# Kernel tuning notes

Hardware: AMD Instinct MI355X
Metric: run time of the kernel (lower is better)

The kernel has to match this reference:

```python
"""One layer of a hybrid autoregressive decoder trunk with parallel head groups.

Inputs:
  x         (BATCH, SEQ, D_MODEL) float32   residual stream
  mem       (BATCH, 256, D_MODEL) float32   fixed memory tokens
  positions (BATCH, SEQ) int32              token positions (rotary)
  per-layer parameters stacked with a leading DEPTH axis.
Output:
  (BATCH, SEQ, D_MODEL) float32

Per layer:
  h = x + W_out[ concat( DiffAttn(group A), StickBreaking(group B) ) ]  on RMSNorm(x),
      with one combined input projection W_in whose columns are partitioned
      among the groups (q/k/v of each mixer).
  h = h + CrossAttn(RMSNorm(h), RMSNorm(mem))   (4 heads)
  h = h + SquaredReLU-MLP(RMSNorm(h))
Final RMSNorm after the stack.
"""
import math
import jax, jax.numpy as jnp
from jax import lax

D_MODEL = 1024
BATCH = 1
SEQ = 16384
DEPTH = 1

MEM_LEN = 256
HEAD_DIM = 64
MIX_WIDTH = D_MODEL
DA_WIDTH = MIX_WIDTH // 2
SB_WIDTH = MIX_WIDTH - DA_WIDTH
DA_HEADS = DA_WIDTH // (2 * HEAD_DIM)
DA_V = 2 * HEAD_DIM
SB_HEADS = SB_WIDTH // HEAD_DIM
DA_Q_COLS = DA_HEADS * 2 * HEAD_DIM
DA_K_COLS = DA_HEADS * 2 * HEAD_DIM
DA_V_COLS = DA_HEADS * DA_V
SB_COLS = SB_HEADS * HEAD_DIM
IN_COLS = DA_Q_COLS + DA_K_COLS + DA_V_COLS + 3 * SB_COLS
ROT_DIM = HEAD_DIM // 4
ROPE_THETA = 500000.0
X_HEADS = 4
X_HEAD_DIM = D_MODEL // X_HEADS
D_FF = 4 * D_MODEL
Q_BLOCK = 128
EPS = 1e-6


def rms_norm(x, g):
    xf = x.astype(jnp.float32)
    y = xf * lax.rsqrt(jnp.mean(xf * xf, axis=-1, keepdims=True) + EPS)
    return (y * g.astype(jnp.float32)).astype(x.dtype)


def rope_tables(positions, dtype):
    inv_freq = ROPE_THETA ** (-jnp.arange(0, ROT_DIM, 2, dtype=jnp.float32) / ROT_DIM)
    ang = positions.astype(jnp.float32)[..., None] * inv_freq
    return jnp.cos(ang).astype(dtype), jnp.sin(ang).astype(dtype)


def apply_partial_rope(x, cos, sin):
    extra = x.ndim - 3
    c = cos.reshape(cos.shape[:2] + (1,) * extra + cos.shape[-1:])
    s = sin.reshape(sin.shape[:2] + (1,) * extra + sin.shape[-1:])
    half = ROT_DIM // 2
    x1, x2, xp = x[..., :half], x[..., half:ROT_DIM], x[..., ROT_DIM:]
    return jnp.concatenate([x1 * c - x2 * s, x2 * c + x1 * s, xp], axis=-1)


def diff_attention(q, k, v, lam, g_subln, lam_init):
    B, S, H = q.shape[0], q.shape[1], q.shape[2]
    nb = S // Q_BLOCK
    scale = 1.0 / math.sqrt(HEAD_DIM)
    kh = k.transpose(0, 2, 3, 1, 4)
    vh = v.transpose(0, 2, 1, 3).astype(jnp.float32)
    qb = q.transpose(0, 2, 3, 1, 4).reshape(B, H, 2, nb, Q_BLOCK, HEAD_DIM)
    qb = jnp.moveaxis(qb, 3, 0)
    qidx = jnp.arange(S, dtype=jnp.int32).reshape(nb, Q_BLOCK)
    kidx = jnp.arange(S, dtype=jnp.int32)

    def block(args):
        qblk, qi = args
        s = jnp.einsum('bhcqd,bhckd->bhcqk', qblk, kh).astype(jnp.float32) * scale
        mask = kidx[None, :] <= qi[:, None]
        p = jax.nn.softmax(jnp.where(mask, s, -jnp.inf), axis=-1)
        w = p[:, :, 0] - lam * p[:, :, 1]
        return jnp.einsum('bhqk,bhkv->bhqv', w, vh)

    o = lax.map(block, (qb, qidx))
    o = o.transpose(1, 0, 3, 2, 4).reshape(B, S, H, DA_V)
    o = rms_norm(o, g_subln) * (1.0 - lam_init)
    return o.reshape(B, S, H * DA_V)


def stick_breaking_attention(q, k, v):
    B, S, H = q.shape[0], q.shape[1], q.shape[2]
    nb = S // Q_BLOCK
    scale = 1.0 / math.sqrt(HEAD_DIM)
    kh = k.transpose(0, 2, 1, 3)
    vh = v.transpose(0, 2, 1, 3).astype(jnp.float32)
    qb = q.transpose(0, 2, 1, 3).reshape(B, H, nb, Q_BLOCK, HEAD_DIM)
    qb = jnp.moveaxis(qb, 2, 0)
    qidx = jnp.arange(S, dtype=jnp.int32).reshape(nb, Q_BLOCK)
    kidx = jnp.arange(S, dtype=jnp.int32)

    def block(args):
        qblk, qi = args
        z = jnp.einsum('bhqd,bhkd->bhqk', qblk, kh).astype(jnp.float32) * scale
        strict = kidx[None, :] < qi[:, None]
        log_beta = jax.nn.log_sigmoid(z)
        log_1mb = jnp.where(strict, jax.nn.log_sigmoid(-z), 0.0)
        between = lax.cumsum(log_1mb, axis=3, reverse=True) - log_1mb
        a = jnp.exp(jnp.where(strict, log_beta + between, -jnp.inf))
        return jnp.einsum('bhqk,bhkd->bhqd', a, vh)

    o = lax.map(block, (qb, qidx))
    return o.transpose(1, 0, 3, 2, 4).reshape(B, S, H * HEAD_DIM)


def cross_attention(h, memn, w_xq, w_xkv, w_xo):
    B, S, _ = h.shape
    q = (h @ w_xq).reshape(B, S, X_HEADS, X_HEAD_DIM)
    kv = memn @ w_xkv
    k = kv[..., :D_MODEL].reshape(B, MEM_LEN, X_HEADS, X_HEAD_DIM)
    v = kv[..., D_MODEL:].reshape(B, MEM_LEN, X_HEADS, X_HEAD_DIM).astype(jnp.float32)
    s = jnp.einsum('bqhd,bkhd->bhqk', q, k).astype(jnp.float32) / math.sqrt(X_HEAD_DIM)
    p = jax.nn.softmax(s, axis=-1)
    o = jnp.einsum('bhqk,bkhd->bqhd', p, v).reshape(B, S, D_MODEL).astype(h.dtype)
    return o @ w_xo


def setup_inputs(seed: int = 0) -> dict:
    key = jax.random.key(seed)
    ks = jax.random.split(key, 24)
    f32 = jnp.float32

    def w(k, shape, fan_in):
        return jax.random.normal(k, shape, f32) * (fan_in ** -0.5)

    def gain(k, shape):
        return 1.0 + 0.02 * jax.random.normal(k, shape, f32)

    L = DEPTH
    return {
        "x": jax.random.normal(ks[0], (BATCH, SEQ, D_MODEL), f32),
        "mem": jax.random.normal(ks[1], (BATCH, MEM_LEN, D_MODEL), f32),
        "positions": jnp.broadcast_to(jnp.arange(SEQ, dtype=jnp.int32), (BATCH, SEQ)),
        "g_mix": gain(ks[2], (L, D_MODEL)),
        "w_in": w(ks[3], (L, D_MODEL, IN_COLS), D_MODEL),
        "lambda_q1": 0.1 * jax.random.normal(ks[4], (L, HEAD_DIM), f32),
        "lambda_k1": 0.1 * jax.random.normal(ks[5], (L, HEAD_DIM), f32),
        "lambda_q2": 0.1 * jax.random.normal(ks[6], (L, HEAD_DIM), f32),
        "lambda_k2": 0.1 * jax.random.normal(ks[7], (L, HEAD_DIM), f32),
        "g_subln": gain(ks[8], (L, DA_V)),
        "w_out": w(ks[9], (L, MIX_WIDTH, D_MODEL), MIX_WIDTH),
        "g_cross": gain(ks[10], (L, D_MODEL)),
        "g_mem": gain(ks[11], (L, D_MODEL)),
        "w_xq": w(ks[12], (L, D_MODEL, D_MODEL), D_MODEL),
        "w_xkv": w(ks[13], (L, D_MODEL, 2 * D_MODEL), D_MODEL),
        "w_xo": w(ks[14], (L, D_MODEL, D_MODEL), D_MODEL),
        "g_mlp": gain(ks[15], (L, D_MODEL)),
        "w_up": w(ks[16], (L, D_MODEL, D_FF), D_MODEL),
        "w_down": w(ks[17], (L, D_FF, D_MODEL), D_FF),
        "g_final": gain(ks[18], (D_MODEL,)),
    }


def reference(x, mem, positions, g_mix, w_in, lambda_q1, lambda_k1, lambda_q2, lambda_k2,
              g_subln, w_out, g_cross, g_mem, w_xq, w_xkv, w_xo, g_mlp, w_up, w_down,
              g_final):
    B, S, _ = x.shape
    cos, sin = rope_tables(positions, x.dtype)
    h = x
    for l in range(DEPTH):
        lam_init = 0.8 - 0.6 * math.exp(-0.3 * l)
        u = rms_norm(h, g_mix[l]) @ w_in[l]
        o0 = 0
        qa = u[..., o0:o0 + DA_Q_COLS].reshape(B, S, DA_HEADS, 2, HEAD_DIM); o0 += DA_Q_COLS
        ka = u[..., o0:o0 + DA_K_COLS].reshape(B, S, DA_HEADS, 2, HEAD_DIM); o0 += DA_K_COLS
        va = u[..., o0:o0 + DA_V_COLS].reshape(B, S, DA_HEADS, DA_V); o0 += DA_V_COLS
        qs = u[..., o0:o0 + SB_COLS].reshape(B, S, SB_HEADS, HEAD_DIM); o0 += SB_COLS
        ksb = u[..., o0:o0 + SB_COLS].reshape(B, S, SB_HEADS, HEAD_DIM); o0 += SB_COLS
        vs = u[..., o0:o0 + SB_COLS].reshape(B, S, SB_HEADS, HEAD_DIM)
        qa = apply_partial_rope(qa, cos, sin)
        ka = apply_partial_rope(ka, cos, sin)
        lam = (jnp.exp(jnp.sum(lambda_q1[l].astype(jnp.float32) * lambda_k1[l].astype(jnp.float32)))
               - jnp.exp(jnp.sum(lambda_q2[l].astype(jnp.float32) * lambda_k2[l].astype(jnp.float32)))
               + lam_init)
        ya = diff_attention(qa, ka, va, lam, g_subln[l], lam_init)
        yb = stick_breaking_attention(qs, ksb, vs)
        y = jnp.concatenate([ya.astype(h.dtype), yb.astype(h.dtype)], axis=-1)
        h = h + y @ w_out[l]
        h = h + cross_attention(rms_norm(h, g_cross[l]), rms_norm(mem, g_mem[l]),
                                w_xq[l], w_xkv[l], w_xo[l])
        a = jnp.square(jax.nn.relu(rms_norm(h, g_mlp[l]) @ w_up[l]))
        h = h + a @ w_down[l]
    return rms_norm(h, g_final)
```

## Files before the change

### kernel.hip

```cpp
#include <hip/hip_runtime.h>
#include <hip/hip_cooperative_groups.h>
#include <cstdio>
#include <cstdint>
namespace cg = cooperative_groups;
namespace pg8 {
#define PG8_LAS __attribute__((address_space(3)))
typedef unsigned short bf16_t;
typedef short bf16x8 __attribute__((ext_vector_type(8)));
typedef float f32x4 __attribute__((ext_vector_type(4)));
typedef unsigned u32x4 __attribute__((ext_vector_type(4)));
constexpr int BM = 256, BK = 64, HALF = 128, HTB = HALF * BK * 2  , STAGE_BYTES = 8 * HTB, NXCD = 8, WGM = 8;

__host__ __device__ __forceinline__ int lds_byte(int r, int c) { const int st = (r >> 4) * 2 + (c >> 5), rr = r & 15, cc = c & 31, ob = rr * 64 + cc * 2; return st * 1024 + (ob ^ (((ob >> 9) & 1) << 5)); }
__host__ __device__ __forceinline__ void stage_rc(int b, int& R, int& C) { const int st = b / 1024, sb = b % 1024, swz = sb ^ (((sb >> 9) & 1) << 5); R = (st >> 1) * 16 + swz / 64; C = (st & 1) * 32 + (swz % 64) / 2; }
__host__ __device__ __forceinline__ int perm32(int rho) { const int n = rho >> 4, i = rho & 15; return 8 * (i >> 2) + 4 * n + (i & 3); }

struct Unit { int pm, pn; };
struct Gemm { const bf16_t* A; const bf16_t* Bt; int M, N, K, lda, ldb; };

struct StaticOrder {
    int nM, nN, nwg, G, c;
    __host__ __device__ void init(int M, int N, int G_, int c_) { nM = M / BM; nN = N / BM; nwg = nM * nN; G = G_; c = c_; }
    __host__ __device__ bool next(int i, Unit& u) const {
        const long L = (long)i * G + c; if (L >= nwg) return false;
// ... 145 lines not shown
constexpr size_t WS_SSQ1 = 0, WS_SSQ2 = 65536, WS_SSQ3 = 131072, WS_ROPE = 262144;
constexpr size_t WS_MEMN = 1536 * 1024, WS_KV = 2 * MiB, WS_BAR = 3 * MiB, BAR_BYTES = 16384;
constexpr size_t WS_WIN = 4 * MiB, WS_WOUT = 10 * MiB, WS_WXQ = 12 * MiB, WS_WXKV = 14 * MiB, WS_WXO = 18 * MiB, WS_WUP = 20 * MiB, WS_WDN = 28 * MiB, WS_WQK = 36 * MiB, WS_WVO = 38 * MiB;
constexpr size_t WS_XN = 40 * MiB, WS_P = 40 * MiB;
constexpr size_t WS_QD = 72 * MiB, WS_KD = 88 * MiB, WS_QS = 104 * MiB, WS_KS = 120 * MiB, WS_VT = 136 * MiB;
constexpr size_t WS_ACT = 40 * MiB;
constexpr size_t WS_Y = 168 * MiB, WS_H2B = 168 * MiB, WS_H1B = 200 * MiB, WS_END = 232 * MiB;

constexpr int LDS_BYTES = 136 * 1024;

__device__ __forceinline__ unsigned cvtpk(float lo, float hi) { unsigned r; asm volatile("v_cvt_pk_bf16_f32 %0, %1, %2" : "=v"(r) : "v"(lo), "v"(hi)); return r; }
__device__ __forceinline__ unsigned short f2bf(float f) { return (unsigned short)(cvtpk(f, f) & 0xffffu); }
__device__ __forceinline__ float wave_sum(float v) {
#pragma unroll
    for (int o = 1; o < 64; o <<= 1) v += __shfl_xor(v, o);
    return v;
}
__device__ __forceinline__ int crow(int r, int hi) { return (r & 3) + 8 * (r >> 2) + 4 * hi; }

using pg8::Unit;

struct EpiInProj {
    static constexpr bool PERM = true, AFTER_DRAIN = false;
    bf16 *Qd, *Kd, *Qs, *Ks, *Vt; const float2* rope; const float* rstd0;
    __device__ __forceinline__ void operator()(const f32x4 (&acc)[2][2][4][2], const Unit& u, int wr, int wc, int fr, int fq) const {
        const int region = u.pn >> 1;
        const int row0 = u.pm * 256 + wr * 64 + fr;
        if (region == 2 || region == 5) {
            const int vrow0 = (region == 5 ? 512 : 0) + (u.pn & 1) * 256 + wc * 32 + 8 * fq;
#pragma unroll
            for (int ai = 0; ai < 2; ++ai)
#pragma unroll
                for (int m = 0; m < 4; ++m) {
                    const int row = row0 + ai * 128 + m * 16; const int x = row & 15;
                    const int pos = (row & ~15) | (x & 3) | ((x & 4) << 1) | ((x & 8) >> 1);
                    const float rs = rstd0[row];
#pragma unroll
                    for (int bj = 0; bj < 2; ++bj)
#pragma unroll
                        for (int n = 0; n < 2; ++n)
#pragma unroll
                            for (int e = 0; e < 4; ++e) Vt[(size_t)(vrow0 + bj * 128 + 4 * n + e) * SEQ + pos] = f2bf(acc[ai][bj][m][n][e] * rs);
                }
        } else {
            bf16* base = region == 0 ? Qd : region == 1 ? Kd : region == 3 ? Qs : Ks;
            const float sc = region == 0 ? 0.125f * LOG2E : region == 3 ? 0.125f : 1.f;
            const bool rope_on = (region < 2) && ((wc & 1) == 0);
            const int d0 = (wc & 1) * 32 + 8 * fq;
#pragma unroll
            for (int ai = 0; ai < 2; ++ai)
#pragma unroll
                for (int m = 0; m < 4; ++m) {
                    const int row = row0 + ai * 128 + m * 16;
                    const float scr_ = sc * rstd0[row];
#pragma unroll
                    for (int bj = 0; bj < 2; ++bj) {
                        const int head = (u.pn & 1) * 4 + 2 * bj + (wc >> 1);
                        f32x4 v0 = acc[ai][bj][m][0], v1 = acc[ai][bj][m][1];
                        if (rope_on) {
                            f32x4 p0, p1;
#pragma unroll
                            for (int e = 0; e < 4; ++e) { p0[e] = __shfl_xor(v0[e], 16); p1[e] = __shfl_xor(v1[e], 16); }
                            if (fq < 2) {
                                const float sg = fq == 0 ? -1.f : 1.f;
                                const float2* rp = rope + (size_t)row * 8;
#pragma unroll
                                for (int e = 0; e < 4; ++e) {
                                    const float2 c0 = rp[e], c1 = rp[4 + e];
                                    v0[e] = v0[e] * c0.x + sg * p0[e] * c0.y;
                                    v1[e] = v1[e] * c1.x + sg * p1[e] * c1.y;
                                }
                            }
                        }
                        u32x4 w; w.x = cvtpk(v0[0] * scr_, v0[1] * scr_); w.y = cvtpk(v0[2] * scr_, v0[3] * scr_); w.z = cvtpk(v1[0] * scr_, v1[1] * scr_); w.w = cvtpk(v1[2] * scr_, v1[3] * scr_);
                        *(u32x4*)(base + ((size_t)head * SEQ + row) * 64 + d0) = w;
                    }
                }
        }
    }
};

__device__ __forceinline__ f32x4 bf4_to_f32(u32x2 w) { f32x4 r; r[0] = __uint_as_float(w.x << 16); r[1] = __uint_as_float(w.x & 0xffff0000u); r[2] = __uint_as_float(w.y << 16); r[3] = __uint_as_float(w.y & 0xffff0000u); return r; }
template <bool BASE_BF16> struct EpiRes {
    static constexpr bool PERM = false, AFTER_DRAIN = false;
    const void* base; bf16* outb; float* ssq;
    __device__ __forceinline__ void operator()(const f32x4 (&acc)[2][2][4][2], const Unit& u, int wr, int wc, int fr, int fq) const {
        const int col0 = u.pn * 256 + wc * 32 + 4 * fq;
#pragma unroll
        for (int ai = 0; ai < 2; ++ai)
#pragma unroll
            for (int m = 0; m < 4; ++m) {
                const int row = u.pm * 256 + ai * 128 + wr * 64 + m * 16 + fr; const size_t off = (size_t)row * DM + col0; float s = 0.f;
#pragma unroll
                for (int bj = 0; bj < 2; ++bj)
#pragma unroll
                    for (int n = 0; n < 2; ++n) {
                        const f32x4 b = BASE_BF16 ? bf4_to_f32(__builtin_nontemporal_load((const u32x2*)((const bf16*)base + off + bj * 128 + n * 16))) : __builtin_nontemporal_load((const f32x4*)((const float*)base + off + bj * 128 + n * 16));
                        const f32x4 o = b + acc[ai][bj][m][n];
                        s += (o[0] * o[0] + o[1] * o[1]) + (o[2] * o[2] + o[3] * o[3]);
                        u32x2 w; w.x = cvtpk(o[0], o[1]); w.y = cvtpk(o[2], o[3]); *(u32x2*)(outb + off + bj * 128 + n * 16) = w;
                    }
                s += __shfl_xor(s, 16); s += __shfl_xor(s, 32);
                if (fq == 0) atomicAdd(ssq + row, s);
            }
    }
};

struct EpiResF32 {
    static constexpr bool PERM = false, AFTER_DRAIN = false;
    const bf16* base; float* out; float* ssq;
    __device__ __forceinline__ void operator()(const f32x4 (&acc)[2][2][4][2], const Unit& u, int wr, int wc, int fr, int fq) const {
        const int col0 = u.pn * 256 + wc * 32 + 4 * fq;
#pragma unroll
        for (int ai = 0; ai < 2; ++ai)
#pragma unroll
            for (int m = 0; m < 4; ++m) {
                const int row = u.pm * 256 + ai * 128 + wr * 64 + m * 16 + fr; const size_t off = (size_t)row * DM + col0; float s = 0.f;
#pragma unroll
                for (int bj = 0; bj < 2; ++bj)
#pragma unroll
                    for (int n = 0; n < 2; ++n) {
                        const f32x4 o = bf4_to_f32(*(const u32x2*)(base + off + bj * 128 + n * 16)) + acc[ai][bj][m][n];
                        *(f32x4*)(out + off + bj * 128 + n * 16) = o; s += (o[0] * o[0] + o[1] * o[1]) + (o[2] * o[2] + o[3] * o[3]);
                    }
                s += __shfl_xor(s, 16); s += __shfl_xor(s, 32);
                if (fq == 0) atomicAdd(ssq + row, s);
            }
    }
};

struct EpiPlain {
    static constexpr bool PERM = true, AFTER_DRAIN = false;
    bf16* O; int ldc, row_off, col_off; const float* colscale; float scale;
    __device__ __forceinline__ void operator()(const f32x4 (&acc)[2][2][4][2], const Unit& u, int wr, int wc, int fr, int fq) const {
#pragma unroll
        for (int bj = 0; bj < 2; ++bj) {
            const int col = u.pn * 256 + bj * 128 + wc * 32 + 8 * fq;
            f32x4 c0 = (f32x4){scale, scale, scale, scale}, c1 = c0;
            if (colscale) { c0 = *(const f32x4*)(colscale + col) * scale; c1 = *(const f32x4*)(colscale + col + 4) * scale; }
#pragma unroll
            for (int ai = 0; ai < 2; ++ai)
#pragma unroll
                for (int m = 0; m < 4; ++m) {
                    const int row = row_off + u.pm * 256 + ai * 128 + wr * 64 + m * 16 + fr;
                    const f32x4 v0 = acc[ai][bj][m][0] * c0, v1 = acc[ai][bj][m][1] * c1;
                    u32x4 w; w.x = cvtpk(v0[0], v0[1]); w.y = cvtpk(v0[2], v0[3]); w.z = cvtpk(v1[0], v1[1]); w.w = cvtpk(v1[2], v1[3]);
                    *(u32x4*)(O + (size_t)row * ldc + col_off + col) = w;
                }
        }
    }
};

struct EpiUp {
    static constexpr bool PERM = true, AFTER_DRAIN = false;
    const float* ssq; bf16* O;
    __device__ __forceinline__ void operator()(const f32x4 (&acc)[2][2][4][2], const Unit& u, int wr, int wc, int fr, int fq) const {
#pragma unroll
        for (int ai = 0; ai < 2; ++ai)
#pragma unroll
            for (int m = 0; m < 4; ++m) {
                const int row = u.pm * 256 + ai * 128 + wr * 64 + m * 16 + fr;
                const float rstd = 1.0f / sqrtf(ssq[row] * (1.0f / DM) + RMS_EPS);
#pragma unroll
                for (int bj = 0; bj < 2; ++bj) {
                    f32x4 v0 = acc[ai][bj][m][0] * rstd, v1 = acc[ai][bj][m][1] * rstd;
#pragma unroll
                    for (int e = 0; e < 4; ++e) { const float a = fmaxf(v0[e], 0.f), b = fmaxf(v1[e], 0.f); v0[e] = a * a; v1[e] = b * b; }
                    u32x4 w; w.x = cvtpk(v0[0], v0[1]); w.y = cvtpk(v0[2], v0[3]); w.z = cvtpk(v1[0], v1[1]); w.w = cvtpk(v1[2], v1[3]);
                    *(u32x4*)(O + (size_t)row * FF + u.pn * 256 + bj * 128 + wc * 32 + 8 * fq) = w;
                }
            }
    }
};

struct EpiCrossSoftmax {
    static constexpr bool PERM = true, AFTER_DRAIN = true;
    const float* ssq; bf16* P;
    __device__ __forceinline__ void fused(f32x4 (&acc)[2][2][4][2], const Unit& u, int wr, int wc, int fr, int fq, LAS unsigned char* lds, int wid, int lane) const {
        LAS float* Pm = (LAS float*)lds; LAS float* Ps = (LAS float*)(lds + 4096);
#pragma unroll
        for (int ai = 0; ai < 2; ++ai)
#pragma unroll
            for (int m = 0; m < 4; ++m) {
                const int r = ai * 128 + wr * 64 + m * 16 + fr;
                const float rstd = LOG2E / sqrtf(ssq[u.pm * 256 + r] * (1.0f / DM) + RMS_EPS);
                float mx = -3.0e38f;
#pragma unroll
                for (int bj = 0; bj < 2; ++bj)
#pragma unroll
                    for (int n = 0; n < 2; ++n)
#pragma unroll
                        for (int e = 0; e < 4; ++e) { const float v = acc[ai][bj][m][n][e] * rstd; acc[ai][bj][m][n][e] = v; mx = fmaxf(mx, v); }
                mx = fmaxf(mx, __shfl_xor(mx, 16)); mx = fmaxf(mx, __shfl_xor(mx, 32));
                if (fq == 0) Pm[r * 4 + wc] = mx;
            }
        __syncthreads();
#pragma unroll
        for (int ai = 0; ai < 2; ++ai)
#pragma unroll
            for (int m = 0; m < 4; ++m) {
                const int r = ai * 128 + wr * 64 + m * 16 + fr;
                const f32x4 pm = *(const LAS f32x4*)(Pm + r * 4);
                const float M = fmaxf(fmaxf(pm[0], pm[1]), fmaxf(pm[2], pm[3]));
                float s = 0.f;
#pragma unroll
                for (int bj = 0; bj < 2; ++bj)
#pragma unroll
                    for (int n = 0; n < 2; ++n)
#pragma unroll
                        for (int e = 0; e < 4; ++e) { const float p = __builtin_amdgcn_exp2f(acc[ai][bj][m][n][e] - M); acc[ai][bj][m][n][e] = p; s += p; }
                s += __shfl_xor(s, 16); s += __shfl_xor(s, 32);
                if (fq == 0) Ps[r * 4 + wc] = s;
            }
        __syncthreads();
#pragma unroll
        for (int ai = 0; ai < 2; ++ai)
#pragma unroll
            for (int m = 0; m < 4; ++m) {
                const int r = ai * 128 + wr * 64 + m * 16 + fr;
                const f32x4 ps = *(const LAS f32x4*)(Ps + r * 4);
                const float inv = 1.0f / ((ps[0] + ps[1]) + (ps[2] + ps[3]));
#pragma unroll
                for (int bj = 0; bj < 2; ++bj) {
                    const f32x4 v0 = acc[ai][bj][m][0] * inv, v1 = acc[ai][bj][m][1] * inv;
                    u32x4 w; w.x = cvtpk(v0[0], v0[1]); w.y = cvtpk(v0[2], v0[3]); w.z = cvtpk(v1[0], v1[1]); w.w = cvtpk(v1[2], v1[3]);
                    *(u32x4*)(P + (size_t)(u.pm * 256 + r) * DM + u.pn * 256 + bj * 128 + wc * 32 + 8 * fq) = w;
                }
            }
        __syncthreads();
    }
};

struct EpiResFinal {
    static constexpr bool PERM = false, AFTER_DRAIN = true;
    const bf16* base; float* out; float* ssq; unsigned* cnt; const float* gfin;
    __device__ __forceinline__ void fused(f32x4 (&acc)[2][2][4][2], const Unit& u, int wr, int wc, int fr, int fq, LAS unsigned char* lds, int wid, int lane) const {
        const int col0 = u.pn * 256 + wc * 32 + 4 * fq;
#pragma unroll
        for (int ai = 0; ai < 2; ++ai)
#pragma unroll
            for (int m = 0; m < 4; ++m) {
                const int row = u.pm * 256 + ai * 128 + wr * 64 + m * 16 + fr; const size_t off = (size_t)row * DM + col0; float s = 0.f;
#pragma unroll
                for (int bj = 0; bj < 2; ++bj)
#pragma unroll
                    for (int n = 0; n < 2; ++n) {
                        const f32x4 b = bf4_to_f32(*(const u32x2*)(base + off + bj * 128 + n * 16)); const f32x4 o = b + acc[ai][bj][m][n];
                        acc[ai][bj][m][n] = o; s += (o[0] * o[0] + o[1] * o[1]) + (o[2] * o[2] + o[3] * o[3]);
                    }
                s += __shfl_xor(s, 16); s += __shfl_xor(s, 32);
                if (fq == 0) atomicAdd(ssq + row, s);
            }
        asm volatile("s_waitcnt vmcnt(0)" ::: "memory");
        __syncthreads();
        if (threadIdx.x == 0) {
            __builtin_amdgcn_fence(__ATOMIC_RELEASE, "agent");
            asm volatile("s_waitcnt vmcnt(0)" ::: "memory");
            __hip_atomic_fetch_add(cnt + u.pm, 1u, __ATOMIC_RELAXED, __HIP_MEMORY_SCOPE_AGENT);
            unsigned sp = 0;
            while (__hip_atomic_load(cnt + u.pm, __ATOMIC_RELAXED, __HIP_MEMORY_SCOPE_AGENT) < 4u) { __builtin_amdgcn_s_sleep(1); if (++sp > (1u << 22)) break; }
            __builtin_amdgcn_fence(__ATOMIC_ACQUIRE, "agent");
        }
        __syncthreads();
#pragma unroll
        for (int ai = 0; ai < 2; ++ai)
#pragma unroll
            for (int m = 0; m < 4; ++m) {
                const int row = u.pm * 256 + ai * 128 + wr * 64 + m * 16 + fr; const size_t off = (size_t)row * DM + col0;
                const float rstd = 1.0f / sqrtf(__hip_atomic_load(ssq + row, __ATOMIC_RELAXED, __HIP_MEMORY_SCOPE_AGENT) * (1.0f / DM) + RMS_EPS);
#pragma unroll
                for (int bj = 0; bj < 2; ++bj)
#pragma unroll
                    for (int n = 0; n < 2; ++n) {
                        const f32x4 g = *(const f32x4*)(gfin + col0 + bj * 128 + n * 16);
                        *(f32x4*)(out + off + bj * 128 + n * 16) = acc[ai][bj][m][n] * rstd * g;
                    }
            }
    }
};

struct SmallOrder {
    int c0, nN, n, c;
    __device__ __forceinline__ bool next(int i, Unit& u) const { if (i) return false; const int L = c - c0; if (L < 0 || L >= n) return false; u.pm = L / nN; u.pn = L % nN; return true; }
    __device__ __forceinline__ void a_ready(const Unit&) const {}
    __device__ __forceinline__ void done(const Unit&) const {}
};

__device__ __forceinline__ void p0_transpose_item(const float* W, int K, int N, bf16* WT, const float* gain, LAS float* scr, int item, int lane) {
    const int nblk = N / 32, kb = item / nblk, nb = item % nblk, k0 = 64 * kb, n0 = 32 * nb;
#pragma unroll
    for (int i = 0; i < 8; ++i) {
        const int kk = 8 * i + (lane >> 3), nn = 4 * (lane & 7);
        f32x4 v = __builtin_nontemporal_load((const f32x4*)(W + (size_t)(k0 + kk) * N + n0 + nn)); if (gain) v = v * gain[k0 + kk];
        LAS float* d = scr + kk * 33 + nn; d[0] = v[0]; d[1] = v[1]; d[2] = v[2]; d[3] = v[3];
    }
    asm volatile("s_waitcnt lgkmcnt(0)" ::: "memory");
    const int c = lane & 7;
#pragma unroll
    for (int j = 0; j < 4; ++j) { const int n = (lane >> 3) + 8 * j; const LAS float* s = scr + (8 * c) * 33 + n;
        u32x4 o; o.x = cvtpk(s[0 * 33], s[1 * 33]); o.y = cvtpk(s[2 * 33], s[3 * 33]); o.z = cvtpk(s[4 * 33], s[5 * 33]); o.w = cvtpk(s[6 * 33], s[7 * 33]);
        *(u32x4*)(WT + (size_t)(n0 + n) * K + k0 + 8 * c) = o; }
    asm volatile("s_waitcnt lgkmcnt(0)" ::: "memory");
}
__device__ __forceinline__ void rms_row_to_bf16(const float* xrow, const float* g, bf16* orow, int lane) {
    const f32x4* xr = (const f32x4*)xrow + lane; const f32x4* gr = (const f32x4*)g + lane;
    f32x4 v[4]; float s = 0.f;
#pragma unroll
    for (int j = 0; j < 4; ++j) { v[j] = __builtin_nontemporal_load(xr + 64 * j); s += (v[j][0] * v[j][0] + v[j][1] * v[j][1]) + (v[j][2] * v[j][2] + v[j][3] * v[j][3]); }
    const float rstd = 1.0f / sqrtf(wave_sum(s) * (1.0f / DM) + RMS_EPS);
    u32x2* o8 = (u32x2*)orow + lane;
#pragma unroll
    for (int j = 0; j < 4; ++j) { const f32x4 gg = gr[64 * j]; u32x2 w; w.x = cvtpk(v[j][0] * rstd * gg[0], v[j][1] * rstd * gg[1]); w.y = cvtpk(v[j][2] * rstd * gg[2], v[j][3] * rstd * gg[3]); o8[64 * j] = w; }
}

__device__ __forceinline__ void row_to_bf16_rstd(const float* xrow, bf16* orow, float* rstd_out, int lane) {
    const f32x4* xr = (const f32x4*)xrow + lane;
    f32x4 v[4]; float s = 0.f;
#pragma unroll
    for (int j = 0; j < 4; ++j) { v[j] = __builtin_nontemporal_load(xr + 64 * j); s += (v[j][0] * v[j][0] + v[j][1] * v[j][1]) + (v[j][2] * v[j][2] + v[j][3] * v[j][3]); }
    s = wave_sum(s);
    if (lane == 0) *rstd_out = 1.0f / sqrtf(s * (1.0f / DM) + RMS_EPS);
    u32x2* o8 = (u32x2*)orow + lane;
#pragma unroll
    for (int j = 0; j < 4; ++j) { u32x2 w; w.x = cvtpk(v[j][0], v[j][1]); w.y = cvtpk(v[j][2], v[j][3]); o8[64 * j] = w; }
}

__device__ __forceinline__ void sb_wave_unit(int head, int qsub, const bf16* Qs, const bf16* Ks, const bf16* Vt, bf16* Y, int lane) {
    const int r32 = lane & 31, hi = lane >> 5;
    const int t0 = qsub * 32;
    const bf16* qp = Qs + ((size_t)head * SEQ + t0 + r32) * 64 + 8 * hi;
    bf16x8 qf[4];
#pragma unroll
    for (int s = 0; s < 4; ++s) qf[s] = *(const bf16x8*)(qp + 16 * s);
    f32x16 o0 = {}, o1 = {};
    float C = 0.f;
    const bf16* kbase = Ks + (size_t)head * SEQ * 64 + (size_t)r32 * 64 + 8 * hi;
    const bf16* vbase = Vt + (size_t)(512 + head * 64 + r32) * SEQ + 8 * hi;
    for (int kv0 = t0; kv0 >= 0; kv0 -= 32) {
        bf16x8 kf[4], vf0[2], vf1[2];
#pragma unroll
        for (int s = 0; s < 4; ++s) kf[s] = *(const bf16x8*)(kbase + (size_t)kv0 * 64 + 16 * s);
#pragma unroll
        for (int s = 0; s < 2; ++s) { vf0[s] = *(const bf16x8*)(vbase + kv0 + 16 * s); vf1[s] = *(const bf16x8*)(vbase + (size_t)32 * SEQ + kv0 + 16 * s); }
        f32x16 z = {};
#pragma unroll
        for (int s = 0; s < 4; ++s) z = __builtin_amdgcn_mfma_f32_32x32x16_bf16(kf[s], qf[s], z, 0, 0, 0);
        const bool diag = (kv0 == t0);
        float lm[16], sn[16];
#pragma unroll
        for (int r = 0; r < 16; ++r) {
            const float zz = z[r];
            const float e = __expf(-fabsf(zz));
            const float lp = __logf(1.0f + e);
            const bool valid = (!diag) || (crow(r, hi) < r32);
            lm[r] = valid ? -(fmaxf(zz, 0.f) + lp) : 0.f;
            sn[r] = valid ? (fmaxf(-zz, 0.f) + lp) : 1.0e30f;
        }
        float gs[4], ot[4], T[4];
// ... 336 lines not shown

__device__ __forceinline__ void xcd_barrier(const XcdBarrier& b) {
    asm volatile("s_waitcnt vmcnt(0)" ::: "memory");
    __syncthreads();
    if (threadIdx.x == 0) {
        unsigned* bar = b.bar;
        __builtin_amdgcn_s_waitcnt(0);
        unsigned nloc = b.st[0], nx = b.st[1];
        if (nloc == 0u) { xcd_barrier_complete(bar, b.x, nloc, nx); b.st[0] = nloc; b.st[1] = nx; }
        const unsigned old = xb_add(&bar[XB_XSUB(b.x)], 1u);
        const unsigned gen = old / nloc;
        if (old + 1u == (gen + 1u) * nloc) {
            __builtin_amdgcn_fence(__ATOMIC_RELEASE, "agent");
            asm volatile("s_waitcnt vmcnt(0)" ::: "memory");
            const unsigned og = xb_add(&bar[XB_TOP], 1u);
            const unsigned tg = og / nx;
            if (og + 1u == (tg + 1u) * nx) xb_add(&bar[XB_TOPGEN], 1u);
            else XB_SPIN(xb_ld(&bar[XB_TOPGEN]) == tg, bar);
            __builtin_amdgcn_fence(__ATOMIC_ACQUIRE, "agent");
            xb_add(&bar[XB_XGEN(b.x)], 1u);
            asm volatile("s_waitcnt vmcnt(0)" ::: "memory");
        } else {
            XB_SPIN(xb_ld(&bar[XB_XGEN(b.x)]) == gen, bar);
            __builtin_amdgcn_fence(__ATOMIC_ACQUIRE, "agent");
            asm volatile("s_waitcnt vmcnt(0)" ::: "memory");
        }
    }
    __syncthreads();
}

#ifndef MK_N_LAUNCHES
#define MK_N_LAUNCHES 1
#endif
constexpr int N_PHASES = 9;
struct Args { const void* in[20]; float* out; unsigned char* ws; int ph_lo, ph_hi; };

__global__ void __launch_bounds__(512, 2) mega_fwd(Args args) {
    extern __shared__ __attribute__((aligned(16))) unsigned char lds_raw[];
    LAS unsigned char* lds = (LAS unsigned char*)lds_raw;
    cg::grid_group grid = cg::this_grid();
    const int G = gridDim.x, bx = blockIdx.x, NGW = G * 8;
#define PHASE_IDS int tid = threadIdx.x; asm volatile("" : "+v"(tid)); const int lane = tid & 63, wave = __builtin_amdgcn_readfirstlane(tid >> 6), gw = bx * 8 + wave; (void)lane; (void)gw;
    unsigned char* ws = args.ws;
    const float* x = (const float*)args.in[0]; const float* mem = (const float*)args.in[1]; const int* positions = (const int*)args.in[2];
    const float* g_mix = (const float*)args.in[3]; const float* w_in = (const float*)args.in[4];
    const float* lq1 = (const float*)args.in[5]; const float* lk1 = (const float*)args.in[6]; const float* lq2 = (const float*)args.in[7]; const float* lk2 = (const float*)args.in[8];
    const float* g_subln = (const float*)args.in[9]; const float* w_out = (const float*)args.in[10]; const float* g_cross = (const float*)args.in[11]; const float* g_mem = (const float*)args.in[12];
    const float* w_xq = (const float*)args.in[13]; const float* w_xkv = (const float*)args.in[14]; const float* w_xo = (const float*)args.in[15]; const float* g_mlp = (const float*)args.in[16];
    const float* w_up = (const float*)args.in[17]; const float* w_down = (const float*)args.in[18]; const float* g_final = (const float*)args.in[19];
    float* out = args.out;
    float* rstd0 = (float*)(ws + 196608); float* ssq1 = (float*)(ws + WS_SSQ1); float* ssq2 = (float*)(ws + WS_SSQ2); float* ssq3 = (float*)(ws + WS_SSQ3);
    float2* rope = (float2*)(ws + WS_ROPE);
    bf16* memn = (bf16*)(ws + WS_MEMN); bf16* kvb = (bf16*)(ws + WS_KV);
    bf16* Win_t = (bf16*)(ws + WS_WIN); bf16* Wout_t = (bf16*)(ws + WS_WOUT); bf16* Wxq_b = (bf16*)(ws + WS_WXQ); bf16* Wxkv_t = (bf16*)(ws + WS_WXKV); bf16* Wxo_t = (bf16*)(ws + WS_WXO);
    bf16* Wup_t = (bf16*)(ws + WS_WUP); bf16* Wdn_t = (bf16*)(ws + WS_WDN); bf16* Wqk_t = (bf16*)(ws + WS_WQK); bf16* Wvo_t = (bf16*)(ws + WS_WVO);
    bf16* XN = (bf16*)(ws + WS_XN); bf16* Pb = (bf16*)(ws + WS_P);
    bf16* Qd = (bf16*)(ws + WS_QD); bf16* Kd = (bf16*)(ws + WS_KD); bf16* Qs = (bf16*)(ws + WS_QS); bf16* Ks = (bf16*)(ws + WS_KS); bf16* Vt = (bf16*)(ws + WS_VT);
    bf16* Act = (bf16*)(ws + WS_ACT); bf16* Yb = (bf16*)(ws + WS_Y); bf16* H2b = (bf16*)(ws + WS_H2B); bf16* H1b = (bf16*)(ws + WS_H1B);

    const int lo = args.ph_lo, hi_ = args.ph_hi;
#define IN(k) (lo <= (k) && (k) < hi_)
    volatile LAS unsigned* bst = (volatile LAS unsigned*)(lds + 132096);
    if (threadIdx.x < 2) bst[threadIdx.x] = 0u;
    __syncthreads();
    XcdBarrier bar = xcd_barrier_post((unsigned*)(ws + WS_BAR), bst);
    if (lo < 0) grid.sync();
#define SEAM(k) do { if (IN(k) && IN((k) + 1)) xcd_barrier(bar); } while (0)

    if (IN(0)) {
        PHASE_IDS
        LAS float* scr = (LAS float*)(lds + wave * 16384);
        constexpr int I_IN = 16 * 96, I_OUT = 16 * 32, I_XKV = 16 * 64, I_XO = 16 * 32, I_UP = 16 * 128, I_DN = 64 * 32;
        for (int it = gw; it < I_XKV; it += NGW) p0_transpose_item(w_xkv, DM, 2 * DM, Wxkv_t, nullptr, scr, it, lane);
        for (int m = gw; m < MEML; m += NGW) rms_row_to_bf16(mem + (size_t)m * DM, g_mem, memn + (size_t)m * DM, lane);
        xcd_barrier(bar);
        const int NB = (G > 8) ? G - 8 : G;
        if (G > 8 && bx >= NB) {
            pg8::Gemm g{memn, Wxkv_t, MEML, 2 * DM, DM, DM, DM}; SmallOrder S{NB, 8, 8, bx};
            EpiPlain E{kvb, 2 * DM, 0, 0, nullptr, 1.0f};
            pg8::gemm_phase<EpiPlain, SmallOrder, true, true>(lds, g, S, E);
        }
        if (bx < NB) {
            const int gwl = bx * 8 + wave, NGWL = NB * 8;
            constexpr int NITEMS = I_IN + I_OUT + I_XO;
            for (int it = gwl; it < NITEMS; it += NGWL) {
                int r = it;
                if (r < I_IN) { p0_transpose_item(w_in, DM, INC, Win_t, g_mix, scr, r, lane); continue; } r -= I_IN;
                if (r < I_OUT) { p0_transpose_item(w_out, DM, DM, Wout_t, nullptr, scr, r, lane); continue; } r -= I_OUT;
                p0_transpose_item(w_xo, DM, DM, Wxo_t, nullptr, scr, r, lane);
            }
            const int gt = bx * 512 + tid, NGT = NB * 512;
            for (int i = gt; i < DM * DM / 4; i += NGT) { const f32x4 v = __builtin_nontemporal_load((const f32x4*)w_xq + i); u32x2 w; w.x = cvtpk(v[0], v[1]); w.y = cvtpk(v[2], v[3]); ((u32x2*)Wxq_b)[i] = w; }
            for (int i = gt; i < SEQ * 8; i += NGT) {
                const int row = i >> 3, k = i & 7;
                const float inv_freq = (float)pow(500000.0, -(double)k / 8.0);
                const float ang = (float)positions[row] * inv_freq;
                rope[i] = make_float2((float)cos((double)ang), (float)sin((double)ang));
            }
            for (int i = gt; i < SEQ; i += NGT) { ssq1[i] = 0.f; ssq2[i] = 0.f; ssq3[i] = 0.f; }
            for (int m = gwl; m < SEQ; m += NGWL) row_to_bf16_rstd(x + (size_t)m * DM, XN + (size_t)m * DM, rstd0 + m, lane);
        }
    }
    SEAM(0);
    if (IN(1)) {
        pg8::Gemm g{XN, Win_t, SEQ, INC, DM, DM, DM}; pg8::StaticOrder S; S.init(SEQ, INC, G, bx);
        EpiInProj E{Qd, Kd, Qs, Ks, Vt, rope, rstd0};
        pg8::gemm_phase<EpiInProj, pg8::StaticOrder, true, true>(lds, g, S, E);
    }
    SEAM(1);
    if (IN(2)) {
        PHASE_IDS
#pragma unroll 1
        for (int j = 0; j < 8; ++j) {
            const int hh = j & 3; const bool qk = j < 4;
            pg8::Gemm g{qk ? kvb + hh * 256 : Wxo_t + hh * 256, qk ? Wxq_b + hh * 256 : kvb + DM + hh * 256, qk ? 256 : DM, qk ? DM : 256, 256, qk ? 2 * DM : DM, qk ? DM : 2 * DM};
            SmallOrder S{4 * j, qk ? 4 : 1, 4, bx};
            EpiPlain E{qk ? Wqk_t : Wvo_t, DM, qk ? hh * 256 : 0, qk ? 0 : hh * 256, qk ? g_cross : nullptr, qk ? 0.0625f : 1.0f};
            pg8::gemm_phase<EpiPlain, SmallOrder, true, true>(lds, g, S, E);
        }
        for (int uu = gw; uu < 8 * (SEQ / 32); uu += NGW) sb_wave_unit(uu & 7, uu >> 3, Qs, Ks, Vt, Yb, lane);
        float lam;
        { const float a = wave_sum(lq1[lane] * lk1[lane]), b = wave_sum(lq2[lane] * lk2[lane]); lam = expf(a) - expf(b) + LAM_INIT; }
        __syncthreads();
        for (int p = bx; p < 256; p += G) {
            const int h = p & 3, pp = p >> 2;
#pragma unroll 1
            for (int k = 0; k < 2; ++k) diff_unit(h, k ? pp : 127 - pp, Qd, Kd, Vt, Yb, g_subln, lam, lds);
        }
        {
            const int nb0 = (G > 32) ? 32 : 0;
            if (bx >= nb0) {
                PHASE_IDS
                constexpr int I_UP = 16 * 128, I_DN = 64 * 32;
                LAS float* scr = (LAS float*)(lds + wave * 16384);
#pragma unroll 1
                for (int it = (bx - nb0) * 8 + wave; it < I_UP + I_DN; it += (G - nb0) * 8) {
                    const bool up = it < I_UP;
                    p0_transpose_item(up ? w_up : w_down, up ? DM : FF, up ? FF : DM, up ? Wup_t : Wdn_t, up ? g_mlp : nullptr, scr, up ? it : it - I_UP, lane);
                }
            }
        }
    }
    SEAM(2);
    if (IN(3)) {
        pg8::Gemm g{Yb, Wout_t, SEQ, DM, DM, DM, DM}; pg8::StaticOrder S; S.init(SEQ, DM, G, bx);
        EpiRes<true> E{XN, H1b, ssq1};
        pg8::gemm_phase<EpiRes<true>, pg8::StaticOrder, true, true>(lds, g, S, E);
    }
    SEAM(3);
    if (IN(4)) {
        pg8::Gemm g{H1b, Wqk_t, SEQ, DM, DM, DM, DM}; pg8::StaticOrder S; S.init(SEQ, DM, G, bx);
        EpiCrossSoftmax E{ssq1, Pb};
        pg8::gemm_phase<EpiCrossSoftmax, pg8::StaticOrder, false, true>(lds, g, S, E);
    }
    SEAM(4);
    if (IN(5)) {
        pg8::Gemm g{Pb, Wvo_t, SEQ, DM, DM, DM, DM}; pg8::StaticOrder S; S.init(SEQ, DM, G, bx);
        EpiRes<true> E{H1b, H2b, ssq2};
        pg8::gemm_phase<EpiRes<true>, pg8::StaticOrder, true, true>(lds, g, S, E);
    }
    SEAM(5);
    if (IN(6)) {
        pg8::Gemm g{H2b, Wup_t, SEQ, FF, DM, DM, DM}; pg8::StaticOrder S; S.init(SEQ, FF, G, bx);
        EpiUp E{ssq2, Act};
        pg8::gemm_phase<EpiUp, pg8::StaticOrder, true, true>(lds, g, S, E);
    }
    SEAM(6);
    const bool fuse_final = (G == 256);
    if (IN(7)) {
        pg8::Gemm g{Act, Wdn_t, SEQ, DM, FF, FF, FF}; pg8::StaticOrder S; S.init(SEQ, DM, G, bx);
        if (fuse_final) {
            EpiResFinal E{H2b, out, ssq3, (unsigned*)(ws + WS_BAR + 14336), g_final};
            pg8::gemm_phase<EpiResFinal, pg8::StaticOrder, false, true>(lds, g, S, E);
        } else {
            EpiResF32 E{H2b, out, ssq3};
            pg8::gemm_phase<EpiResF32, pg8::StaticOrder, true, true>(lds, g, S, E);
        }
    }
    if (!fuse_final) {
        SEAM(7);
        if (IN(8)) {
            PHASE_IDS
            for (int m = gw; m < SEQ; m += NGW) {
                const float rstd = 1.0f / sqrtf(ssq3[m] * (1.0f / DM) + RMS_EPS);
                f32x4* orow = (f32x4*)(out + (size_t)m * DM) + lane; const f32x4* gr = (const f32x4*)g_final + lane;
#pragma unroll
                for (int j = 0; j < 4; ++j) { const f32x4 v = orow[64 * j]; orow[64 * j] = v * rstd * gr[64 * j]; }
            }
        }
    }
#undef IN
#undef SEAM
}

extern "C" void kernel_launch(void* const* d_in, const int* in_sizes, int n_in, void* d_out, int out_size, void* d_ws, size_t ws_size, hipStream_t stream) {
    static int grid = 0;
    if (grid == 0) {
        if (n_in != 20 || out_size != SEQ * DM || ws_size < WS_END) { fprintf(stderr, "kernel_launch: unexpected shapes (n_in %d out %d ws %zu)\n", n_in, out_size, ws_size); grid = -1; return; }
        int dev = 0, cus = 0, per_cu = 0;
        (void)hipGetDevice(&dev); (void)hipDeviceGetAttribute(&cus, hipDeviceAttributeMultiprocessorCount, dev);
        if (hipFuncSetAttribute((const void*)mega_fwd, hipFuncAttributeMaxDynamicSharedMemorySize, LDS_BYTES) != hipSuccess) { fprintf(stderr, "kernel_launch: hipFuncSetAttribute failed\n"); grid = -1; return; }
        if (hipOccupancyMaxActiveBlocksPerMultiprocessor(&per_cu, (const void*)mega_fwd, 512, LDS_BYTES) != hipSuccess || per_cu < 1) per_cu = 1;
        (void)hipGetLastError();
        grid = cus * per_cu;
        fprintf(stderr, "kernel_launch: grid %d (cus %d x %d)\n", grid, cus, per_cu);
    }
    if (grid < 0) return;
    Args a{};
    for (int i = 0; i < 20; ++i) a.in[i] = d_in[i];
    a.out = (float*)d_out; a.ws = (unsigned char*)d_ws;
#if MK_N_LAUNCHES == 1
    if (hipMemsetAsync((char*)d_ws + WS_BAR, 0, BAR_BYTES, stream) != hipSuccess) { fprintf(stderr, "kernel_launch: hipMemsetAsync failed\n"); return; }
    a.ph_lo = 0; a.ph_hi = N_PHASES;
    void* kargs[] = {&a};
    hipError_t e = hipLaunchCooperativeKernel((const void*)mega_fwd, dim3(grid), dim3(512), kargs, LDS_BYTES, stream);
    if (e != hipSuccess) fprintf(stderr, "cooperative launch failed: %s (grid %d)\n", hipGetErrorString(e), grid);
#else
    for (int p = 0; p < N_PHASES; ++p) { a.ph_lo = p; a.ph_hi = p + 1; hipLaunchKernelGGL(mega_fwd, dim3(grid), dim3(512), LDS_BYTES, stream, a); }
#endif
}
```

Measured before the change: 1.008 ms.

## Use permuted residual epilogue layout and move MLP weight transposes to phase 0

Switches the residual epilogues to the permuted accumulator layout (PERM=true), so each lane handles 8 contiguous columns with 16-byte loads and stores instead of two 8-byte accesses. It also moves the w_up/w_down transpose work from the tail of phase 2 into the phase-0 weight-prep loop, next to the other weight transposes. This shortens phase 2, which is dominated by attention, but makes phase 0 longer. Correctness depends on the GEMM's PERM column mapping matching the new 8*fq indexing.

```diff
diff --git a/kernel.hip b/kernel.hip
--- a/kernel.hip
+++ b/kernel.hip
@@ -251,24 +251,25 @@
 
 __device__ __forceinline__ f32x4 bf4_to_f32(u32x2 w) { f32x4 r; r[0] = __uint_as_float(w.x << 16); r[1] = __uint_as_float(w.x & 0xffff0000u); r[2] = __uint_as_float(w.y << 16); r[3] = __uint_as_float(w.y & 0xffff0000u); return r; }
 template <bool BASE_BF16> struct EpiRes {
-    static constexpr bool PERM = false, AFTER_DRAIN = false;
+    static constexpr bool PERM = true, AFTER_DRAIN = false;
     const void* base; bf16* outb; float* ssq;
     __device__ __forceinline__ void operator()(const f32x4 (&acc)[2][2][4][2], const Unit& u, int wr, int wc, int fr, int fq) const {
-        const int col0 = u.pn * 256 + wc * 32 + 4 * fq;
+        const int col0 = u.pn * 256 + wc * 32 + 8 * fq;
 #pragma unroll
         for (int ai = 0; ai < 2; ++ai)
 #pragma unroll
             for (int m = 0; m < 4; ++m) {
                 const int row = u.pm * 256 + ai * 128 + wr * 64 + m * 16 + fr; const size_t off = (size_t)row * DM + col0; float s = 0.f;
 #pragma unroll
-                for (int bj = 0; bj < 2; ++bj)
-#pragma unroll
-                    for (int n = 0; n < 2; ++n) {
-                        const f32x4 b = BASE_BF16 ? bf4_to_f32(__builtin_nontemporal_load((const u32x2*)((const bf16*)base + off + bj * 128 + n * 16))) : __builtin_nontemporal_load((const f32x4*)((const float*)base + off + bj * 128 + n * 16));
-                        const f32x4 o = b + acc[ai][bj][m][n];
-                        s += (o[0] * o[0] + o[1] * o[1]) + (o[2] * o[2] + o[3] * o[3]);
-                        u32x2 w; w.x = cvtpk(o[0], o[1]); w.y = cvtpk(o[2], o[3]); *(u32x2*)(outb + off + bj * 128 + n * 16) = w;
-                    }
+                for (int bj = 0; bj < 2; ++bj) {
+                    f32x4 b0, b1;
+                    if (BASE_BF16) { const u32x4 w = __builtin_nontemporal_load((const u32x4*)((const bf16*)base + off + bj * 128)); u32x2 lo, hi; lo.x = w.x; lo.y = w.y; hi.x = w.z; hi.y = w.w; b0 = bf4_to_f32(lo); b1 = bf4_to_f32(hi); }
+                    else { b0 = __builtin_nontemporal_load((const f32x4*)((const float*)base + off + bj * 128)); b1 = __builtin_nontemporal_load((const f32x4*)((const float*)base + off + bj * 128 + 4)); }
+                    const f32x4 o0 = b0 + acc[ai][bj][m][0], o1 = b1 + acc[ai][bj][m][1];
+                    s += ((o0[0] * o0[0] + o0[1] * o0[1]) + (o0[2] * o0[2] + o0[3] * o0[3])) + ((o1[0] * o1[0] + o1[1] * o1[1]) + (o1[2] * o1[2] + o1[3] * o1[3]));
+                    u32x4 wo; wo.x = cvtpk(o0[0], o0[1]); wo.y = cvtpk(o0[2], o0[3]); wo.z = cvtpk(o1[0], o1[1]); wo.w = cvtpk(o1[2], o1[3]);
+                    *(u32x4*)(outb + off + bj * 128) = wo;
+                }
                 s += __shfl_xor(s, 16); s += __shfl_xor(s, 32);
                 if (fq == 0) atomicAdd(ssq + row, s);
             }
@@ -401,22 +402,22 @@
 };
 
 struct EpiResFinal {
-    static constexpr bool PERM = false, AFTER_DRAIN = true;
+    static constexpr bool PERM = true, AFTER_DRAIN = true;
     const bf16* base; float* out; float* ssq; unsigned* cnt; const float* gfin;
     __device__ __forceinline__ void fused(f32x4 (&acc)[2][2][4][2], const Unit& u, int wr, int wc, int fr, int fq, LAS unsigned char* lds, int wid, int lane) const {
-        const int col0 = u.pn * 256 + wc * 32 + 4 * fq;
+        const int col0 = u.pn * 256 + wc * 32 + 8 * fq;
 #pragma unroll
         for (int ai = 0; ai < 2; ++ai)
 #pragma unroll
             for (int m = 0; m < 4; ++m) {
                 const int row = u.pm * 256 + ai * 128 + wr * 64 + m * 16 + fr; const size_t off = (size_t)row * DM + col0; float s = 0.f;
 #pragma unroll
-                for (int bj = 0; bj < 2; ++bj)
-#pragma unroll
-                    for (int n = 0; n < 2; ++n) {
-                        const f32x4 b = bf4_to_f32(*(const u32x2*)(base + off + bj * 128 + n * 16)); const f32x4 o = b + acc[ai][bj][m][n];
-                        acc[ai][bj][m][n] = o; s += (o[0] * o[0] + o[1] * o[1]) + (o[2] * o[2] + o[3] * o[3]);
-                    }
+                for (int bj = 0; bj < 2; ++bj) {
+                    const u32x4 w = *(const u32x4*)(base + off + bj * 128); u32x2 lo, hi; lo.x = w.x; lo.y = w.y; hi.x = w.z; hi.y = w.w;
+                    const f32x4 o0 = bf4_to_f32(lo) + acc[ai][bj][m][0], o1 = bf4_to_f32(hi) + acc[ai][bj][m][1];
+                    acc[ai][bj][m][0] = o0; acc[ai][bj][m][1] = o1;
+                    s += ((o0[0] * o0[0] + o0[1] * o0[1]) + (o0[2] * o0[2] + o0[3] * o0[3])) + ((o1[0] * o1[0] + o1[1] * o1[1]) + (o1[2] * o1[2] + o1[3] * o1[3]));
+                }
                 s += __shfl_xor(s, 16); s += __shfl_xor(s, 32);
                 if (fq == 0) atomicAdd(ssq + row, s);
             }
@@ -441,8 +442,8 @@
                 for (int bj = 0; bj < 2; ++bj)
 #pragma unroll
                     for (int n = 0; n < 2; ++n) {
-                        const f32x4 g = *(const f32x4*)(gfin + col0 + bj * 128 + n * 16);
-                        *(f32x4*)(out + off + bj * 128 + n * 16) = acc[ai][bj][m][n] * rstd * g;
+                        const f32x4 g = *(const f32x4*)(gfin + col0 + bj * 128 + 4 * n);
+                        *(f32x4*)(out + off + bj * 128 + 4 * n) = acc[ai][bj][m][n] * rstd * g;
                     }
             }
     }
@@ -945,12 +946,14 @@
         }
         if (bx < NB) {
             const int gwl = bx * 8 + wave, NGWL = NB * 8;
-            constexpr int NITEMS = I_IN + I_OUT + I_XO;
+            constexpr int NITEMS = I_IN + I_OUT + I_XO + I_UP + I_DN;
             for (int it = gwl; it < NITEMS; it += NGWL) {
                 int r = it;
                 if (r < I_IN) { p0_transpose_item(w_in, DM, INC, Win_t, g_mix, scr, r, lane); continue; } r -= I_IN;
                 if (r < I_OUT) { p0_transpose_item(w_out, DM, DM, Wout_t, nullptr, scr, r, lane); continue; } r -= I_OUT;
-                p0_transpose_item(w_xo, DM, DM, Wxo_t, nullptr, scr, r, lane);
+                if (r < I_XO) { p0_transpose_item(w_xo, DM, DM, Wxo_t, nullptr, scr, r, lane); continue; } r -= I_XO;
+                if (r < I_UP) { p0_transpose_item(w_up, DM, FF, Wup_t, g_mlp, scr, r, lane); continue; } r -= I_UP;
+                p0_transpose_item(w_down, FF, DM, Wdn_t, nullptr, scr, r, lane);
             }
             const int gt = bx * 512 + tid, NGT = NB * 512;
             for (int i = gt; i < DM * DM / 4; i += NGT) { const f32x4 v = __builtin_nontemporal_load((const f32x4*)w_xq + i); u32x2 w; w.x = cvtpk(v[0], v[1]); w.y = cvtpk(v[2], v[3]); ((u32x2*)Wxq_b)[i] = w; }
@@ -989,19 +992,6 @@
             const int h = p & 3, pp = p >> 2;
 #pragma unroll 1
             for (int k = 0; k < 2; ++k) diff_unit(h, k ? pp : 127 - pp, Qd, Kd, Vt, Yb, g_subln, lam, lds);
-        }
-        {
-            const int nb0 = (G > 32) ? 32 : 0;
-            if (bx >= nb0) {
-                PHASE_IDS
-                constexpr int I_UP = 16 * 128, I_DN = 64 * 32;
-                LAS float* scr = (LAS float*)(lds + wave * 16384);
-#pragma unroll 1
-                for (int it = (bx - nb0) * 8 + wave; it < I_UP + I_DN; it += (G - nb0) * 8) {
-                    const bool up = it < I_UP;
-                    p0_transpose_item(up ? w_up : w_down, up ? DM : FF, up ? FF : DM, up ? Wup_t : Wdn_t, up ? g_mlp : nullptr, scr, up ? it : it - I_UP, lane);
-                }
-            }
         }
     }
     SEAM(2);
```

Result: no change. 988.5 us (-1.9%).
